# Kernel tuning notes

Hardware: AMD Instinct MI355X
Metric: run time of the kernel (lower is better)

## Reference

```python
"""One inference step (DEPTH layers) of a hybrid causal decoder for two request groups sharing weights.

Layer (post-norm, DeepNorm residual scaling, alpha=(2*DEPTH)^(1/4)):
  h = x @ w_in + b_in, columns split into [conv value | conv gate | pool input]
  head group A (Conformer conv, 8 heads x 64 ch): GLU -> causal depthwise conv (width 31) -> per-token group norm -> swish
  head group B (multi-scale pooling, 4 channel groups x 128): trailing mean over 2/4/8/16 positions (cumulative-sum form) minus token,
      per-group linear map, per-channel scale
  x = LN1(alpha*x + concat(A, B) @ w_out)
  x = LN2(alpha*x + CrossAttn(x, memory K/V))      (4 heads x 256 over 256 memory tokens)
  x = LN3(alpha*x + relu(x@w1+b1)^2 @ w2 + b2)

Inputs:
  x_prompt (BATCH, SEQ, D_MODEL), positions 0..SEQ-1
  x_sample (DEC_BATCH, DEC_SEQ, D_MODEL), positions PAST_LEN..PAST_LEN+DEC_SEQ-1
  mem_prompt (BATCH, N_MEM, D_MODEL)
  cache_mem_k, cache_mem_v (DEPTH, DEC_BATCH, N_MEM, X_HEADS, X_HEAD_DIM)
  state_conv (DEPTH, DEC_BATCH, CONV_WIDTH-1, D_CONV)   last 30 depthwise-conv input rows
  state_pool (DEPTH, DEC_BATCH, POOL_CTX, D_POOL)        last 15 pooling input rows
  weights stacked with leading DEPTH axis.
Output tuple:
  (y_prompt (BATCH, SEQ, D_MODEL),
   y_sample (DEC_BATCH, DEC_SEQ, D_MODEL),
   new_mem_k_prompt (DEPTH, BATCH, N_MEM, X_HEADS, X_HEAD_DIM),
   new_mem_v_prompt (DEPTH, BATCH, N_MEM, X_HEADS, X_HEAD_DIM),
   new_conv_prompt (DEPTH, BATCH, CONV_WIDTH-1, D_CONV),
   new_conv_sample (DEPTH, DEC_BATCH, CONV_WIDTH-1, D_CONV),
   new_pool_prompt (DEPTH, BATCH, POOL_CTX, D_POOL),
   new_pool_sample (DEPTH, DEC_BATCH, POOL_CTX, D_POOL))
"""
import jax, jax.numpy as jnp
from jax import lax

D_MODEL = 1024
BATCH = 8
SEQ = 2048
DEPTH = 1
DEC_BATCH = 128
DEC_SEQ = 4
PAST_LEN = 16384

D_CONV = D_MODEL // 2
D_POOL = D_MODEL - D_CONV
D_MIX = D_CONV + D_POOL
CONV_WIDTH = 31
CONV_CTX = CONV_WIDTH - 1
CONV_HEADS = 8
POOL_WINDOWS = (2, 4, 8, 16)
N_POOL_GROUPS = len(POOL_WINDOWS)
POOL_GROUP = D_POOL // N_POOL_GROUPS
POOL_CTX = max(POOL_WINDOWS) - 1
N_MEM = 256
X_HEADS = 4
X_HEAD_DIM = D_MODEL // X_HEADS
D_FF = 4 * D_MODEL
LN_EPS = 1e-5
DN_ALPHA = (2.0 * DEPTH) ** 0.25
DN_BETA = (8.0 * DEPTH) ** -0.25


def layer_norm(x, g, b):
    xf = x.astype(jnp.float32)
    mu = jnp.mean(xf, axis=-1, keepdims=True)
    var = jnp.mean(jnp.square(xf - mu), axis=-1, keepdims=True)
    y = (xf - mu) * lax.rsqrt(var + LN_EPS)
    return (y * g.astype(jnp.float32) + b.astype(jnp.float32)).astype(x.dtype)


def group_norm_tokens(x, g, b):
    B, T, C = x.shape
    xf = x.astype(jnp.float32).reshape(B, T, CONV_HEADS, C // CONV_HEADS)
    mu = jnp.mean(xf, axis=-1, keepdims=True)
    var = jnp.mean(jnp.square(xf - mu), axis=-1, keepdims=True)
    y = ((xf - mu) * lax.rsqrt(var + LN_EPS)).reshape(B, T, C)
    return (y * g.astype(jnp.float32) + b.astype(jnp.float32)).astype(x.dtype)


def conv_branch(u, ctx, conv_w, conv_b, gn_g, gn_b):
    u_ext = jnp.concatenate([ctx.astype(u.dtype), u], axis=1)
    y = lax.conv_general_dilated(
        u_ext, conv_w[:, None, :].astype(u.dtype), window_strides=(1,), padding="VALID",
        dimension_numbers=("NWC", "WIO", "NWC"), feature_group_count=D_CONV)
    y = group_norm_tokens(y + conv_b, gn_g, gn_b)
    return jax.nn.silu(y), u_ext[:, -CONV_CTX:]


def pool_branch(p, ctx, pos0, pool_w, pool_scale):
    B, T, _ = p.shape
    p_ext = jnp.concatenate([ctx.astype(p.dtype), p], axis=1)
    L = p_ext.shape[1]
    pf = p_ext.astype(jnp.float32).reshape(B, L, N_POOL_GROUPS, POOL_GROUP)
    csum = jnp.cumsum(pf, axis=1)
    pos = pos0 + jnp.arange(T)
    means = []
    for gi, w in enumerate(POOL_WINDOWS):
        c = csum[:, :, gi]
        c_shift = jnp.pad(c, ((0, 0), (w, 0), (0, 0)))[:, :L]
        win_sum = (c - c_shift)[:, POOL_CTX:]
        count = jnp.minimum(pos + 1, w).astype(jnp.float32)[None, :, None]
        means.append(win_sum / count)
    mean = jnp.stack(means, axis=2)
    delta = (mean - pf[:, POOL_CTX:]).astype(p.dtype)
    mixed = jnp.einsum("btgc,gcd->btgd", delta, pool_w).reshape(B, T, D_POOL)
    return mixed * pool_scale, p_ext[:, -POOL_CTX:]


def mem_kv(mem, xk_w, xv_w):
    B, M, _ = mem.shape
    k = (mem @ xk_w).reshape(B, M, X_HEADS, X_HEAD_DIM)
    v = (mem @ xv_w).reshape(B, M, X_HEADS, X_HEAD_DIM)
    return k, v


def cross_attn(x, k, v, xq_w, xo_w):
    B, T, _ = x.shape
    q = (x @ xq_w).reshape(B, T, X_HEADS, X_HEAD_DIM)
    s = jnp.einsum("bthd,bmhd->bhtm", q, k.astype(q.dtype)).astype(jnp.float32) * (X_HEAD_DIM ** -0.5)
    a = jax.nn.softmax(s, axis=-1).astype(x.dtype)
    o = jnp.einsum("bhtm,bmhd->bthd", a, v.astype(x.dtype)).reshape(B, T, D_MODEL)
    return o @ xo_w


def decoder_layer(x, conv_ctx, pool_ctx, mem_k, mem_v, pos0,
                  w_in, b_in, conv_w, conv_b, gn_g, gn_b, pool_w, pool_scale, w_out,
                  ln1_g, ln1_b, xq_w, xo_w, ln2_g, ln2_b, w1, b1, w2, b2, ln3_g, ln3_b):
    h = x @ w_in + b_in
    a, g, p = jnp.split(h, [D_CONV, 2 * D_CONV], axis=-1)
    u = a * jax.nn.sigmoid(g)
    o_conv, conv_new = conv_branch(u, conv_ctx, conv_w, conv_b, gn_g, gn_b)
    o_pool, pool_new = pool_branch(p, pool_ctx, pos0, pool_w, pool_scale)
    mix = jnp.concatenate([o_conv, o_pool], axis=-1) @ w_out
    x = layer_norm(DN_ALPHA * x + mix, ln1_g, ln1_b)
    x = layer_norm(DN_ALPHA * x + cross_attn(x, mem_k, mem_v, xq_w, xo_w), ln2_g, ln2_b)
    f = jnp.square(jax.nn.relu(x @ w1 + b1)) @ w2 + b2
    x = layer_norm(DN_ALPHA * x + f, ln3_g, ln3_b)
    return x, conv_new, pool_new


def setup_inputs(seed: int = 0) -> dict:
    key = jax.random.key(seed)
    ks = iter(jax.random.split(key, 40))
    nrm = lambda shape, scale: jax.random.normal(next(ks), shape, jnp.float32) * scale
    d_in = 2 * D_CONV + D_POOL
    return {
        "x_prompt": nrm((BATCH, SEQ, D_MODEL), 1.0),
        "x_sample": nrm((DEC_BATCH, DEC_SEQ, D_MODEL), 1.0),
        "mem_prompt": nrm((BATCH, N_MEM, D_MODEL), 1.0),
        "cache_mem_k": nrm((DEPTH, DEC_BATCH, N_MEM, X_HEADS, X_HEAD_DIM), 1.0),
        "cache_mem_v": nrm((DEPTH, DEC_BATCH, N_MEM, X_HEADS, X_HEAD_DIM), DN_BETA),
        "state_conv": nrm((DEPTH, DEC_BATCH, CONV_CTX, D_CONV), 0.5),
        "state_pool": nrm((DEPTH, DEC_BATCH, POOL_CTX, D_POOL), 1.0),
        "w_in": nrm((DEPTH, D_MODEL, d_in), D_MODEL ** -0.5),
        "b_in": nrm((DEPTH, d_in), 0.02),
        "conv_w": nrm((DEPTH, CONV_WIDTH, D_CONV), CONV_WIDTH ** -0.5),
        "conv_b": nrm((DEPTH, D_CONV), 0.02),
        "gn_g": 1.0 + nrm((DEPTH, D_CONV), 0.02),
        "gn_b": nrm((DEPTH, D_CONV), 0.02),
        "pool_w": nrm((DEPTH, N_POOL_GROUPS, POOL_GROUP, POOL_GROUP), POOL_GROUP ** -0.5),
        "pool_scale": 1.0 + nrm((DEPTH, D_POOL), 0.1),
        "w_out": nrm((DEPTH, D_MIX, D_MODEL), D_MIX ** -0.5 * DN_BETA),
        "ln1_g": 1.0 + nrm((DEPTH, D_MODEL), 0.02),
        "ln1_b": nrm((DEPTH, D_MODEL), 0.02),
        "xq_w": nrm((DEPTH, D_MODEL, D_MODEL), D_MODEL ** -0.5),
        "xk_w": nrm((DEPTH, D_MODEL, D_MODEL), D_MODEL ** -0.5),
        "xv_w": nrm((DEPTH, D_MODEL, D_MODEL), D_MODEL ** -0.5 * DN_BETA),
        "xo_w": nrm((DEPTH, D_MODEL, D_MODEL), D_MODEL ** -0.5 * DN_BETA),
        "ln2_g": 1.0 + nrm((DEPTH, D_MODEL), 0.02),
        "ln2_b": nrm((DEPTH, D_MODEL), 0.02),
        "w1": nrm((DEPTH, D_MODEL, D_FF), D_MODEL ** -0.5),
        "b1": nrm((DEPTH, D_FF), 0.02),
        "w2": nrm((DEPTH, D_FF, D_MODEL), D_FF ** -0.5 * DN_BETA),
        "b2": nrm((DEPTH, D_MODEL), 0.02),
        "ln3_g": 1.0 + nrm((DEPTH, D_MODEL), 0.02),
        "ln3_b": nrm((DEPTH, D_MODEL), 0.02),
    }


def reference(x_prompt, x_sample, mem_prompt, cache_mem_k, cache_mem_v, state_conv, state_pool,
              w_in, b_in, conv_w, conv_b, gn_g, gn_b, pool_w, pool_scale, w_out,
              ln1_g, ln1_b, xq_w, xk_w, xv_w, xo_w, ln2_g, ln2_b, w1, b1, w2, b2, ln3_g, ln3_b):
    n_prompt = x_prompt.shape[0]
    hp, hs = x_prompt, x_sample
    mk_p, mv_p, conv_p, conv_s, pool_p, pool_s = [], [], [], [], [], []
    for l in range(DEPTH):
        lw = (w_in[l], b_in[l], conv_w[l], conv_b[l], gn_g[l], gn_b[l], pool_w[l], pool_scale[l],
              w_out[l], ln1_g[l], ln1_b[l], xq_w[l], xo_w[l], ln2_g[l], ln2_b[l],
              w1[l], b1[l], w2[l], b2[l], ln3_g[l], ln3_b[l])
        k_p, v_p = mem_kv(mem_prompt, xk_w[l], xv_w[l])
        hp, c_p, q_p = decoder_layer(
            hp, jnp.zeros((n_prompt, CONV_CTX, D_CONV), hp.dtype),
            jnp.zeros((n_prompt, POOL_CTX, D_POOL), hp.dtype), k_p, v_p, 0, *lw)
        hs, c_s, q_s = decoder_layer(
            hs, state_conv[l], state_pool[l], cache_mem_k[l], cache_mem_v[l], PAST_LEN, *lw)
        mk_p.append(k_p)
        mv_p.append(v_p)
        conv_p.append(c_p)
        conv_s.append(c_s)
        pool_p.append(q_p)
        pool_s.append(q_s)
    return (hp, hs, jnp.stack(mk_p), jnp.stack(mv_p), jnp.stack(conv_p), jnp.stack(conv_s),
            jnp.stack(pool_p), jnp.stack(pool_s))
```

## Files before the change

kernel.hip:

```cpp
#include <hip/hip_runtime.h>
#include <hip/hip_cooperative_groups.h>
#include <cstdio>
#include <cstdint>
namespace cg = cooperative_groups;
namespace pg8 {
#define PG8_LAS __attribute__((address_space(3)))
typedef unsigned short bf16_t;
typedef short bf16x8 __attribute__((ext_vector_type(8)));
typedef float f32x4 __attribute__((ext_vector_type(4)));
typedef unsigned u32x4 __attribute__((ext_vector_type(4)));
constexpr int BM = 256, BK = 64, HALF = 128, HTB = HALF * BK * 2  , STAGE_BYTES = 8 * HTB, NXCD = 8, WGM = 8;

__host__ __device__ __forceinline__ int lds_byte(int r, int c) { const int st = (r >> 4) * 2 + (c >> 5), rr = r & 15, cc = c & 31, ob = rr * 64 + cc * 2; return st * 1024 + (ob ^ (((ob >> 9) & 1) << 5)); }
__host__ __device__ __forceinline__ void stage_rc(int b, int& R, int& C) { const int st = b / 1024, sb = b % 1024, swz = sb ^ (((sb >> 9) & 1) << 5); R = (st >> 1) * 16 + swz / 64; C = (st & 1) * 32 + (swz % 64) / 2; }
__host__ __device__ __forceinline__ int perm32(int rho) { const int n = rho >> 4, i = rho & 15; return 8 * (i >> 2) + 4 * n + (i & 3); }

struct Unit { int pm, pn; };
struct Gemm { const bf16_t* A; const bf16_t* Bt; int M, N, K; };

struct StaticOrder {
    int nM, nN, nwg, G, c;
    __host__ __device__ void init(int M, int N, int G_, int c_) { nM = M / BM; nN = N / BM; nwg = nM * nN; G = G_; c = c_; }
    __host__ __device__ bool next(int i, Unit& u) const {
        const long L = (long)i * G + c; if (L >= nwg) return false;
// ... 504 lines not shown
                    }
                if (HAS_STATS) {
                    sum += __shfl_xor(sum, 16); sum += __shfl_xor(sum, 32); sq += __shfl_xor(sq, 16); sq += __shfl_xor(sq, 32);
                    if (fq == 0) { atomicAdd(st + 2 * row, sum); atomicAdd(st + 2 * row + 1, sq); }
                }
            }
    }
};
template <int ACT  , bool HAS_BIAS>
struct EpiFold {
    static constexpr bool PERM = true, AFTER_DRAIN = false;
    bf16_t* O; int ldc; const float* stp; const float* c1; const float* c2; const float* bias; float scale;
    __device__ __forceinline__ void operator()(const f32x4 (&acc)[2][2][4][2], const Unit& u, int wr, int wc, int fr, int fq) const {
        const int colb = u.pn * 256 + 32 * wc + 8 * fq;
        f32x4 c1v[2][2], c2v[2][2];
#pragma unroll
        for (int bj = 0; bj < 2; ++bj)
#pragma unroll
            for (int n = 0; n < 2; ++n) { const int col = colb + 128 * bj + 4 * n; c1v[bj][n] = *(const f32x4*)(c1 + col); c2v[bj][n] = *(const f32x4*)(c2 + col);
                if (HAS_BIAS) c2v[bj][n] = c2v[bj][n] + *(const f32x4*)(bias + col); }
#pragma unroll
        for (int ai = 0; ai < 2; ++ai)
#pragma unroll
            for (int m = 0; m < 4; ++m) {
                const int row = u.pm * 256 + ai * 128 + wr * 64 + m * 16 + fr;
                const f32x2v s2 = *(const f32x2v*)(stp + 2 * row); const float mu = s2.x * (1.0f / DM); const float rs = rsqrtf(fmaxf(s2.y * (1.0f / DM) - mu * mu, 0.f) + LN_EPS);
#pragma unroll
                for (int bj = 0; bj < 2; ++bj) {
                    f32x4 v0 = (acc[ai][bj][m][0] - c1v[bj][0] * mu) * rs + c2v[bj][0], v1 = (acc[ai][bj][m][1] - c1v[bj][1] * mu) * rs + c2v[bj][1];
                    if (ACT == 1) {
#pragma unroll
                        for (int e = 0; e < 4; ++e) { const float a = fmaxf(v0[e], 0.f), c = fmaxf(v1[e], 0.f); v0[e] = a * a; v1[e] = c * c; }
                    }
                    v0 = v0 * scale; v1 = v1 * scale;
                    u32x4 w; w.x = pk2(v0[0], v0[1]); w.y = pk2(v0[2], v0[3]); w.z = pk2(v1[0], v1[1]); w.w = pk2(v1[2], v1[3]);
                    *(u32x4*)(O + (size_t)row * ldc + colb + 128 * bj) = w;
                }
            }
    }
};

constexpr int SG_STRIDE = 528, SG_BOFF = 64 * SG_STRIDE;
template <class Epi>
__device__ __forceinline__ void small_gemm_phase(LAS unsigned char* lds, const bf16_t* A, const bf16_t* Bt, int K, int ld, int ncol64, const Epi& E, int first, int nblk, int bid, int tid) {
    const int lane = tid & 63, wid = tid >> 6, fr = lane & 15, fq = lane >> 4, mt = wid >> 1, nh = wid & 1;
    const int ub = bid - first; if (ub < 0 || ub >= nblk) return;
    const int nch = K >> 8;
    for (int u = ub; u < 8 * ncol64; u += nblk) {
        const int rt = u & 7, ct = u >> 3;
        const int row0 = NPT + 64 * rt, col0 = 64 * ct;
        u32x4 ra[4], rb[4];
#define SG_LOAD(kc) do { _Pragma("unroll") for (int i_ = 0; i_ < 4; ++i_) { const int idx_ = tid + 512 * i_; \
            ra[i_] = *(const u32x4*)(A + (size_t)(row0 + (idx_ >> 5)) * ld + (kc) * 256 + (idx_ & 31) * 8); rb[i_] = *(const u32x4*)(Bt + (size_t)(col0 + (idx_ >> 5)) * ld + (kc) * 256 + (idx_ & 31) * 8); } } while (0)
        SG_LOAD(0);
        f32x4 acc0 = {0.f, 0.f, 0.f, 0.f}, acc1 = {0.f, 0.f, 0.f, 0.f};
        const LAS unsigned char* apl = lds + (16 * mt + fr) * SG_STRIDE + 16 * fq;
        const LAS unsigned char* bpl = lds + SG_BOFF + (32 * nh + fr) * SG_STRIDE + 16 * fq;
#pragma unroll 1
        for (int kc = 0; kc < nch; ++kc) {
            __syncthreads();
#pragma unroll
            for (int i = 0; i < 4; ++i) { const int idx = tid + 512 * i; *(LAS u32x4*)(lds + (idx >> 5) * SG_STRIDE + (idx & 31) * 16) = ra[i]; *(LAS u32x4*)(lds + SG_BOFF + (idx >> 5) * SG_STRIDE + (idx & 31) * 16) = rb[i]; }
            if (kc + 1 < nch) SG_LOAD(kc + 1);
            __syncthreads();
#pragma unroll
            for (int s8 = 0; s8 < 8; ++s8) {
                const bf16x8 a = *(const LAS bf16x8*)(apl + s8 * 64), b0 = *(const LAS bf16x8*)(bpl + s8 * 64), b1 = *(const LAS bf16x8*)(bpl + 16 * SG_STRIDE + s8 * 64);
                acc0 = __builtin_amdgcn_mfma_f32_16x16x32_bf16(b0, a, acc0, 0, 0, 0);
                acc1 = __builtin_amdgcn_mfma_f32_16x16x32_bf16(b1, a, acc1, 0, 0, 0);
            }
        }
#undef SG_LOAD
        E(row0 + 16 * mt + fr, col0 + 32 * nh, fq, acc0, acc1);
    }
    __syncthreads();
}
struct SmallIn {
    const float* b_in; bf16_t* U; bf16_t* P; float* out;
    __device__ __forceinline__ void operator()(int row, int colb, int fq, f32x4 acc0, f32x4 acc1) const {
        const int s = row - NPT;
        if (colb < 1024) {
            const int ch = 16 * (colb >> 5) + 4 * fq;
            const f32x4 av = acc0 + *(const f32x4*)(b_in + ch), gv = acc1 + *(const f32x4*)(b_in + 512 + ch); f32x4 uv;
#pragma unroll
            for (int e = 0; e < 4; ++e) uv[e] = av[e] * fsigmoid(gv[e]);
            u32x2 w; w.x = pk2(uv[0], uv[1]); w.y = pk2(uv[2], uv[3]);
            *(u32x2*)(U + (size_t)row * DC + ch) = w;
            *(f32x4*)(out + OCS + ((size_t)(s >> 2) * 30 + 26 + (s & 3)) * 512 + ch) = uv;
        } else {
#pragma unroll
            for (int t = 0; t < 2; ++t) { const int pc = colb - 1024 + 16 * t + 4 * fq; const f32x4 pv = (t ? acc1 : acc0) + *(const f32x4*)(b_in + 1024 + pc);
                u32x2 w; w.x = pk2(pv[0], pv[1]); w.y = pk2(pv[2], pv[3]);
                *(u32x2*)(P + (size_t)row * DC + pc) = w;
                *(f32x4*)(out + OPS + ((size_t)(s >> 2) * 15 + 11 + (s & 3)) * 512 + pc) = pv; }
        }
    }
};
template <int MODE, bool HAS_F32, bool HAS_BF, bool HAS_STATS, bool HAS_BIAS>
struct SmallRes {
    const bf16_t* xb; const float* stp; const float* g; const float* b;
    float* Rout; bf16_t* Rb; float* st; const float* bias;
    __device__ __forceinline__ void operator()(int row, int colb, int fq, f32x4 acc0, f32x4 acc1) const {
        float mu = 0.f, rs = 1.f;
        if (MODE == 1) { const f32x2v s2 = *(const f32x2v*)(stp + 2 * row); mu = s2.x * (1.0f / DM); rs = rsqrtf(fmaxf(s2.y * (1.0f / DM) - mu * mu, 0.f) + LN_EPS); }
        const bf16_t* xrow = xb + (size_t)row * DM;
        float sum = 0.f, sq = 0.f;
#pragma unroll
        for (int t = 0; t < 2; ++t) { const int col = colb + 16 * t + 4 * fq;
            const u32x2 xw = *(const u32x2*)(xrow + col); f32x4 xv = {bflo(xw.x), bfhi(xw.x), bflo(xw.y), bfhi(xw.y)};
            if (MODE == 1) xv = (xv - mu) * rs * *(const f32x4*)(g + col) + *(const f32x4*)(b + col);
            f32x4 r = xv * DN_ALPHA + (t ? acc1 : acc0);
            if (HAS_BIAS) r = r + *(const f32x4*)(bias + col);
            if (HAS_F32) *(f32x4*)(Rout + (size_t)row * DM + col) = r;
            if (HAS_BF) { u32x2 w; w.x = pk2(r[0], r[1]); w.y = pk2(r[2], r[3]); *(u32x2*)(Rb + (size_t)row * DM + col) = w; }
            if (HAS_STATS) { sum += (r[0] + r[1]) + (r[2] + r[3]); sq += (r[0] * r[0] + r[1] * r[1]) + (r[2] * r[2] + r[3] * r[3]); } }
        if (HAS_STATS) {
            sum += __shfl_xor(sum, 16); sum += __shfl_xor(sum, 32); sq += __shfl_xor(sq, 16); sq += __shfl_xor(sq, 32);
            if (fq == 0) { atomicAdd(st + 2 * row, sum); atomicAdd(st + 2 * row + 1, sq); }
        }
    }
};
template <int ACT, bool HAS_BIAS>
struct SmallFold {
    bf16_t* O; int ldc; const float* stp; const float* c1; const float* c2; const float* bias; float scale;
    __device__ __forceinline__ void operator()(int row, int colb, int fq, f32x4 acc0, f32x4 acc1) const {
        const f32x2v s2 = *(const f32x2v*)(stp + 2 * row); const float mu = s2.x * (1.0f / DM); const float rs = rsqrtf(fmaxf(s2.y * (1.0f / DM) - mu * mu, 0.f) + LN_EPS);
#pragma unroll
        for (int t = 0; t < 2; ++t) { const int col = colb + 16 * t + 4 * fq;
            f32x4 c2v = *(const f32x4*)(c2 + col); if (HAS_BIAS) c2v = c2v + *(const f32x4*)(bias + col);
            f32x4 v = ((t ? acc1 : acc0) - *(const f32x4*)(c1 + col) * mu) * rs + c2v;
            if (ACT == 1) {
#pragma unroll
                for (int e = 0; e < 4; ++e) { const float a = fmaxf(v[e], 0.f); v[e] = a * a; }
            }
            v = v * scale;
            u32x2 w; w.x = pk2(v[0], v[1]); w.y = pk2(v[2], v[3]);
            *(u32x2*)(O + (size_t)row * ldc + col) = w; }
    }
};

__device__ __forceinline__ void gn_swish_store(float v0, float v1, f32x2v gg, f32x2v gb, unsigned* dst) {
    float s = v0 + v1;
#pragma unroll
    for (int o = 1; o < 32; o <<= 1) s += __shfl_xor(s, o);
    const float mean = s * (1.0f / 64.0f); const float d0 = v0 - mean, d1 = v1 - mean;
    float q = d0 * d0 + d1 * d1;
#pragma unroll
    for (int o = 1; o < 32; o <<= 1) q += __shfl_xor(q, o);
    const float rstd = rsqrtf(q * (1.0f / 64.0f) + LN_EPS);
    float y0 = d0 * rstd * gg.x + gb.x, y1 = d1 * rstd * gg.y + gb.y;
    y0 = y0 * fsigmoid(y0); y1 = y1 * fsigmoid(y1);
    *dst = pk2(y0, y1);
}
__device__ __forceinline__ void mixer_prompt_run(const Args& p, int run, int c2) {
    const int b = run >> 7, t0 = (run & 127) * 16;
    const unsigned* U32 = (const unsigned*)p.U(); const unsigned* P32 = (const unsigned*)p.P(); unsigned* M32 = (unsigned*)p.MIX();
    const size_t rowb = (size_t)b * SEQ;
    {
        unsigned pin[31];
#pragma unroll
        for (int i = 0; i < 31; ++i) { const int t = t0 - 15 + i; const unsigned v = P32[(rowb + (t >= 0 ? t : 0)) * 256 + c2]; pin[i] = (t >= 0) ? v : 0u; }
        const int w = 2 << (c2 >> 6);
#pragma unroll
        for (int t = 0; t < 16; ++t) { float s0 = 0.f, s1 = 0.f;
#pragma unroll
            for (int i = 0; i < 16; ++i) { const unsigned v = (i < w) ? pin[15 + t - i] : 0u; s0 += bflo(v); s1 += bfhi(v); }
            const float cnt = (float)min(t0 + t + 1, w); const unsigned cur = pin[15 + t];
            M32[(rowb + t0 + t) * 512 + 256 + c2] = pk2(s0 / cnt - bflo(cur), s1 / cnt - bfhi(cur)); }
    }
    asm volatile("" ::: "memory");
    {
        float w0[31], w1[31];
#pragma unroll
        for (int j = 0; j < 31; ++j) { const f32x2v w = *(const f32x2v*)(p.conv_w() + j * 512 + 2 * c2); w0[j] = w.x; w1[j] = w.y; }
        const f32x2v cb = *(const f32x2v*)(p.conv_b() + 2 * c2);
        const f32x2v gg = *(const f32x2v*)(p.gn_g() + 2 * c2), gb = *(const f32x2v*)(p.gn_b() + 2 * c2);
#pragma unroll 1
        for (int hh = 0; hh < 2; ++hh) {
            float a0[8], a1[8];
#pragma unroll
            for (int t = 0; t < 8; ++t) { a0[t] = cb.x; a1[t] = cb.y; }
#pragma unroll
            for (int i = 0; i < 38; ++i) {
                const int ti = t0 + 8 * hh - 30 + i; unsigned v = U32[(rowb + (ti >= 0 ? ti : 0)) * 256 + c2]; v = (ti >= 0) ? v : 0u; const float x0 = bflo(v), x1 = bfhi(v);
#pragma unroll
                for (int t = 0; t < 8; ++t) { const int j = i - t; if (j >= 0 && j <= 30) { a0[t] = fmaf(w0[j], x0, a0[t]); a1[t] = fmaf(w1[j], x1, a1[t]); } }
                if ((i & 7) == 7) asm volatile("" ::: "memory");
            }
#pragma unroll
            for (int t = 0; t < 8; ++t) gn_swish_store(a0[t], a1[t], gg, gb, M32 + (rowb + t0 + 8 * hh + t) * 512 + c2);
            asm volatile("" ::: "memory");
        }
    }
}
__device__ __forceinline__ void mixer_sample_run(const Args& p, int sb, int c2) {
    const unsigned* U32 = (const unsigned*)p.U(); const unsigned* P32 = (const unsigned*)p.P(); unsigned* M32 = (unsigned*)p.MIX();
    const size_t rowb = (size_t)NPT + (size_t)sb * DECS;
    {
        float w0[31], w1[31];
#pragma unroll
        for (int j = 0; j < 31; ++j) { const f32x2v w = *(const f32x2v*)(p.conv_w() + j * 512 + 2 * c2); w0[j] = w.x; w1[j] = w.y; }
        const f32x2v cb = *(const f32x2v*)(p.conv_b() + 2 * c2);
        float a0[4], a1[4];
#pragma unroll
        for (int t = 0; t < 4; ++t) { a0[t] = cb.x; a1[t] = cb.y; }
#pragma unroll
        for (int i = 0; i < 34; ++i) {
            float x0, x1;
            if (i < 30) { const f32x2v v = *(const f32x2v*)(p.state_conv() + ((size_t)sb * 30 + i) * 512 + 2 * c2); x0 = v.x; x1 = v.y; }
            else { const unsigned v = U32[(rowb + (i - 30)) * 256 + c2]; x0 = bflo(v); x1 = bfhi(v); }
#pragma unroll
            for (int t = 0; t < 4; ++t) { const int j = i - t; if (j >= 0 && j <= 30) { a0[t] = fmaf(w0[j], x0, a0[t]); a1[t] = fmaf(w1[j], x1, a1[t]); } }
        }
        const f32x2v gg = *(const f32x2v*)(p.gn_g() + 2 * c2), gb = *(const f32x2v*)(p.gn_b() + 2 * c2);
#pragma unroll
        for (int t = 0; t < 4; ++t) gn_swish_store(a0[t], a1[t], gg, gb, M32 + (rowb + t) * 512 + c2);
    }
    {
        float q0[19], q1[19];
#pragma unroll
        for (int i = 0; i < 15; ++i) { const f32x2v v = *(const f32x2v*)(p.state_pool() + ((size_t)sb * 15 + i) * 512 + 2 * c2); q0[i] = v.x; q1[i] = v.y; }
#pragma unroll
        for (int t = 0; t < 4; ++t) { const unsigned v = P32[(rowb + t) * 256 + c2]; q0[15 + t] = bflo(v); q1[15 + t] = bfhi(v); }
        const int w = 2 << (c2 >> 6); const float cnt = (float)w;
#pragma unroll
        for (int t = 0; t < 4; ++t) { float s0 = 0.f, s1 = 0.f;
#pragma unroll
            for (int i = 0; i < 16; ++i) { if (i < w) { s0 += q0[15 + t - i]; s1 += q1[15 + t - i]; } }
            M32[(rowb + t) * 512 + 256 + c2] = pk2(s0 / cnt - q0[15 + t], s1 / cnt - q1[15 + t]); }
    }
}
__device__ __forceinline__ void p2_mixer(const Args& p, int G, int bid, int tid) {
    const int half = __builtin_amdgcn_readfirstlane(tid >> 8), c2 = tid & 255;
    for (int it = bid; it < 512 + 64; it += G) {
        if (it < 512) mixer_prompt_run(p, 2 * it + half, c2);
        else mixer_sample_run(p, 2 * (it - 512) + half, c2);
    }
}

#define MFMA32(a, b, c) __builtin_amdgcn_mfma_f32_32x32x16_bf16((a), (b), (c), 0, 0, 0)
constexpr int AT_STRIDE = 528;
__device__ __forceinline__ void attn_prompt_unit(const Args& p, LAS unsigned char* lds, int unit, int tid) {
    const int lane = tid & 63, wid = tid >> 6, r = lane & 31, hi = lane >> 5;
    const int b = unit >> 5, h = (unit >> 3) & 3, qb = unit & 7;
    const size_t qrow = (size_t)b * SEQ + qb * 256 + wid * 32 + r;
    bf16x8 qf[8];
    LAS bf16x8* qlds = (LAS bf16x8*)(lds + 17408 + wid * 8192) + lane;
    { const bf16_t* qp = p.Q() + qrow * DM + h * 256 + 8 * hi;
#pragma unroll
      for (int ks = 0; ks < 8; ++ks) qf[ks] = *(const bf16x8*)(qp + ks * 16);
#pragma unroll
      for (int ks = 0; ks < 8; ++ks) qlds[ks * 64] = *(const bf16x8*)(qp + (8 + ks) * 16); }
    const bf16_t* kbase = p.KB() + (size_t)(b * NMEM) * DM + h * 256;
    const bf16_t* vbase = p.VT() + (size_t)((b * 4 + h) * 256) * 256;
    u32x4 stg[2];
    f32x16 st[8];
#pragma unroll
    for (int t = 0; t < 8; ++t)
#pragma unroll
        for (int i = 0; i < 16; ++i) st[t][i] = 0.f;
#define AT_LOADK(kt) do { _Pragma("unroll") for (int i_ = 0; i_ < 2; ++i_) { const int idx_ = tid + 512 * i_; stg[i_] = *(const u32x4*)(kbase + (size_t)((kt) * 32 + (idx_ >> 5)) * DM + (idx_ & 31) * 8); } } while (0)
#define AT_LOADV(dt) do { _Pragma("unroll") for (int i_ = 0; i_ < 2; ++i_) { const int idx_ = tid + 512 * i_; stg[i_] = *(const u32x4*)(vbase + (size_t)((dt) * 32 + (idx_ >> 5)) * 256 + (idx_ & 31) * 8); } } while (0)
#define AT_WRITE() do { _Pragma("unroll") for (int i_ = 0; i_ < 2; ++i_) { const int idx_ = tid + 512 * i_; *(LAS u32x4*)(lds + (idx_ >> 5) * AT_STRIDE + (idx_ & 31) * 16) = stg[i_]; } } while (0)
    AT_LOADK(0);
#pragma unroll
    for (int kt = 0; kt < 8; ++kt) {
        __syncthreads();
        AT_WRITE();
        if (kt < 7) AT_LOADK(kt + 1); else AT_LOADV(0);
        __syncthreads();
        const LAS unsigned char* ap = lds + r * AT_STRIDE + hi * 16;
#pragma unroll
        for (int ks = 0; ks < 8; ++ks) { const bf16x8 a = *(const LAS bf16x8*)(ap + ks * 32); st[kt] = MFMA32(a, qf[ks], st[kt]); }
#pragma unroll
        for (int ks = 0; ks < 8; ++ks) { const bf16x8 a = *(const LAS bf16x8*)(ap + (8 + ks) * 32); const bf16x8 qb8 = qlds[ks * 64]; st[kt] = MFMA32(a, qb8, st[kt]); }
    }
    float mx = -3.0e38f;
#pragma unroll
    for (int t = 0; t < 8; ++t)
#pragma unroll
        for (int i = 0; i < 16; ++i) mx = fmaxf(mx, st[t][i]);
    mx = fmaxf(mx, __shfl_xor(mx, 32));
    float sum = 0.f;
#pragma unroll
    for (int t = 0; t < 8; ++t)
#pragma unroll
        for (int i = 0; i < 16; ++i) { const float e = __expf(st[t][i] - mx); st[t][i] = e; sum += e; }
    sum += __shfl_xor(sum, 32);
    const float inv = 1.0f / sum;
    bf16x8 pf[16];
#pragma unroll
    for (int t = 0; t < 8; ++t)
#pragma unroll
        for (int s = 0; s < 2; ++s) { u32x4 w; w.x = pk2(st[t][8 * s + 0], st[t][8 * s + 1]); w.y = pk2(st[t][8 * s + 2], st[t][8 * s + 3]); w.z = pk2(st[t][8 * s + 4], st[t][8 * s + 5]); w.w = pk2(st[t][8 * s + 6], st[t][8 * s + 7]);
            pf[2 * t + s] = __builtin_bit_cast(bf16x8, w); }
    bf16_t* orow = p.O() + qrow * DM + h * 256;
#pragma unroll
    for (int dt = 0; dt < 8; ++dt) {
        __syncthreads();
        AT_WRITE();
        if (dt < 7) AT_LOADV(dt + 1);
        __syncthreads();
        f32x16 o;
#pragma unroll
        for (int i = 0; i < 16; ++i) o[i] = 0.f;
        const LAS unsigned char* ap = lds + r * AT_STRIDE + hi * 8;
#pragma unroll
        for (int s16 = 0; s16 < 16; ++s16) { const s16x4 lo = *(const LAS s16x4*)(ap + s16 * 32), hh = *(const LAS s16x4*)(ap + s16 * 32 + 16);
            const bf16x8 a = __builtin_shufflevector(lo, hh, 0, 1, 2, 3, 4, 5, 6, 7); o = MFMA32(a, pf[s16], o); }
#pragma unroll
        for (int g4 = 0; g4 < 4; ++g4) { const int d = dt * 32 + 8 * g4 + 4 * hi;
            u32x2 w; w.x = pk2(o[4 * g4 + 0] * inv, o[4 * g4 + 1] * inv); w.y = pk2(o[4 * g4 + 2] * inv, o[4 * g4 + 3] * inv);
            *(u32x2*)(orow + d) = w; }
    }
    __syncthreads();
#undef AT_LOADK
#undef AT_LOADV
#undef AT_WRITE
}
__device__ __forceinline__ void attn_sample_unit(const Args& p, LAS unsigned char* lds, int unit, int tid) {
    const int lane = tid & 63, wid = tid >> 6;
    const int sb = unit >> 2, h = unit & 3;
    LAS float* S = (LAS float*)lds;
    LAS float* RED = (LAS float*)(lds + 4096);
    const size_t row0 = (size_t)NPT + (size_t)sb * DECS;
    f32x4 qv[4];
#pragma unroll
    for (int i = 0; i < 4; ++i) { const u32x2 w = *(const u32x2*)(p.Q() + (row0 + i) * DM + h * 256 + 4 * lane); qv[i] = (f32x4){bflo(w.x), bfhi(w.x), bflo(w.y), bfhi(w.y)}; }
    const float* kp = p.cache_k() + ((size_t)sb * NMEM * 4 + h) * 256 + 4 * lane;
    const float* vp = p.cache_v() + ((size_t)sb * NMEM * 4 + h) * 256 + 4 * lane;
    const int qi = ((lane & 1) << 1) | ((lane >> 1) & 1);
    f32x4 kv[8], kn[8];
#pragma unroll
    for (int j = 0; j < 8; ++j) kv[j] = *(const f32x4*)(kp + (size_t)(wid * 32 + j) * DM);
#pragma unroll 1
    for (int kk = 0; kk < 4; ++kk) {
        if (kk < 3) {
#pragma unroll
            for (int j = 0; j < 8; ++j) kn[j] = *(const f32x4*)(kp + (size_t)(wid * 32 + (kk + 1) * 8 + j) * DM);
        }
#pragma unroll
        for (int j = 0; j < 8; ++j) {
            float d[4];
#pragma unroll
            for (int i = 0; i < 4; ++i) d[i] = (kv[j][0] * qv[i][0] + kv[j][1] * qv[i][1]) + (kv[j][2] * qv[i][2] + kv[j][3] * qv[i][3]);
            const bool o1 = lane & 1, o2 = lane & 2;
            float k0 = o1 ? d[2] : d[0], k1 = o1 ? d[3] : d[1]; const float s0 = o1 ? d[0] : d[2], s1 = o1 ? d[1] : d[3];
            k0 += __shfl_xor(s0, 1); k1 += __shfl_xor(s1, 1);
            float kq = o2 ? k1 : k0; const float sq = o2 ? k0 : k1;
            kq += __shfl_xor(sq, 2);
            kq += __shfl_xor(kq, 4); kq += __shfl_xor(kq, 8); kq += __shfl_xor(kq, 16); kq += __shfl_xor(kq, 32);
            if (lane < 4) S[(wid * 32 + kk * 8 + j) * 4 + qi] = kq;
        }
#pragma unroll
        for (int j = 0; j < 8; ++j) kv[j] = kn[j];
    }
#pragma unroll
    for (int j = 0; j < 8; ++j) kv[j] = *(const f32x4*)(vp + (size_t)(wid * 32 + j) * DM);
    __syncthreads();
    if (wid < 4) {
        float s[4]; float mx = -3.0e38f;
#pragma unroll
        for (int j = 0; j < 4; ++j) { s[j] = S[(lane + 64 * j) * 4 + wid]; mx = fmaxf(mx, s[j]); }
        mx = wave_max(mx); float sum = 0.f;
#pragma unroll
        for (int j = 0; j < 4; ++j) { s[j] = __expf(s[j] - mx); sum += s[j]; }
        sum = wave_sum(sum); const float inv = 1.0f / sum;
#pragma unroll
        for (int j = 0; j < 4; ++j) S[(lane + 64 * j) * 4 + wid] = s[j] * inv;
    }
    __syncthreads();
    f32x4 acc[4];
#pragma unroll
    for (int i = 0; i < 4; ++i) acc[i] = (f32x4){0.f, 0.f, 0.f, 0.f};
#pragma unroll 1
    for (int kk = 0; kk < 4; ++kk) {
        if (kk < 3) {
#pragma unroll
            for (int j = 0; j < 8; ++j) kn[j] = *(const f32x4*)(vp + (size_t)(wid * 32 + (kk + 1) * 8 + j) * DM);
        }
#pragma unroll
        for (int j = 0; j < 8; ++j) { const f32x4 pv = *(const LAS f32x4*)(S + (wid * 32 + kk * 8 + j) * 4);
#pragma unroll
            for (int i = 0; i < 4; ++i) acc[i] = acc[i] + kv[j] * pv[i]; }
#pragma unroll
        for (int j = 0; j < 8; ++j) kv[j] = kn[j];
    }
#pragma unroll
    for (int i = 0; i < 4; ++i) *(LAS f32x4*)(RED + (wid * 4 + i) * 256 + 4 * lane) = acc[i];
    __syncthreads();
    { const int i = tid >> 7, d = (tid & 127) * 2; float o0 = 0.f, o1 = 0.f;
#pragma unroll
      for (int w = 0; w < 8; ++w) { const f32x2v v = *(const LAS f32x2v*)(RED + (w * 4 + i) * 256 + d); o0 += v.x; o1 += v.y; }
      *(unsigned*)(p.O() + (row0 + i) * DM + h * 256 + d) = pk2(o0, o1); }
    __syncthreads();
}
__device__ __forceinline__ void p5_attention(const Args& p, LAS unsigned char* lds, int G, int bid, int tid) {
    const int vcu = (G % 8 == 0) ? (bid % 8) * (G / 8) + bid / 8 : bid;
    if (vcu & 1) { for (int u = vcu; u < DECB * 4; u += G) attn_sample_unit(p, lds, u, tid); }
    for (int u = vcu; u < NBATCH * 4 * 8; u += G) attn_prompt_unit(p, lds, u, tid);
    if (!(vcu & 1)) { for (int u = vcu; u < DECB * 4; u += G) attn_sample_unit(p, lds, u, tid); }
}

__device__ __forceinline__ void p9_ln3(const Args& p, int G, int bid, int tid) {
    const int lane = tid & 63, gw = bid * 8 + (tid >> 6), NGW = G * 8;
    f32x4 g4[4], b4[4];
#pragma unroll
    for (int j = 0; j < 4; ++j) { g4[j] = ((const f32x4*)p.ln3_g())[lane + 64 * j]; b4[j] = ((const f32x4*)p.ln3_b())[lane + 64 * j]; }
    for (int m = gw; m < MT; m += NGW) {
        const f32x4* xi = (const f32x4*)(p.R1() + (size_t)m * DM) + lane; f32x4* xr = (f32x4*)(p.out() + OY + (size_t)m * DM) + lane;
        f32x4 v[4]; float s = 0.f;
#pragma unroll
        for (int j = 0; j < 4; ++j) { v[j] = xi[64 * j]; s += (v[j].x + v[j].y) + (v[j].z + v[j].w); }
        const float mean = wave_sum(s) * (1.0f / DM); float s2 = 0.f;
#pragma unroll
        for (int j = 0; j < 4; ++j) { v[j] = v[j] - mean; s2 += (v[j].x * v[j].x + v[j].y * v[j].y) + (v[j].z * v[j].z + v[j].w * v[j].w); }
        const float rstd = rsqrtf(wave_sum(s2) * (1.0f / DM) + LN_EPS);
#pragma unroll
        for (int j = 0; j < 4; ++j) xr[64 * j] = v[j] * rstd * g4[j] + b4[j];
    }
}

#define GEMM_PHASE(EpiT, E, A_, B_, M_, N_, K_, c_) do { pg8::Gemm g_{A_, B_, M_, N_, K_}; pg8::StaticOrder S_; S_.init(M_, N_, G, c_); \
        pg8::gemm_phase<EpiT, pg8::StaticOrder, true, true>(lds, g_, S_, E); } while (0)

__global__ void __launch_bounds__(512, 2) fwd_megakernel(Args a) {
    extern __shared__ __attribute__((aligned(16))) unsigned char lds_raw[];
    LAS unsigned char* lds = (LAS unsigned char*)lds_raw;
    cg::grid_group grid = cg::this_grid();
    const int tid = threadIdx.x, bid = blockIdx.x, G = gridDim.x;
    const Args& p = a;
    volatile LAS unsigned* misc = (volatile LAS unsigned*)(lds + 131072 + 1024);
    if (tid < 2) misc[tid] = 0u;
    __syncthreads();
    const XcdBarrier bar = xcd_barrier_post((unsigned*)p.ctl() + CW_BAR, misc);
    const int lo = a.ph_lo, hi = a.ph_hi;
#ifndef PH_MASK
#define PH_MASK 0x3ff
#endif
#define IN(k) (((PH_MASK >> (k)) & 1) && lo <= (k) && (k) < hi)
#define SEAM(k) do { if ((k) + 1 < hi) { if ((k) == 0) grid.sync(); else xcd_barrier(bar); } } while (0)

    if (IN(0)) { p0_prologue(p, lds, G, bid, tid); SEAM(0); }
    if (IN(1)) {
        { EpiIn E{p.b_in(), p.U(), p.P(), p.out()}; GEMM_PHASE(EpiIn, E, p.XB(), p.Win_t(), NPT, DIN, DM, bid); }
        { EpiKV E{p.out(), p.KB(), p.VT()}; const int rot = ((NPT / 256) * (DIN / 256)) % G; GEMM_PHASE(EpiKV, E, p.MB(), p.Wkv_t(), MEMROWS, 2 * DM, DM, (bid + G - rot) % G); }
        { SmallIn E{p.b_in(), p.U(), p.P(), p.out()}; small_gemm_phase(lds, p.XB(), p.Win_t(), DM, DM, DIN / 64, E, G - G / 4, G / 4, bid, tid); }
        SEAM(1);
    }
    if (IN(2)) { p2_mixer(p, G, bid, tid); SEAM(2); }
    if (IN(3)) { { typedef EpiRes<0, false, true, true, false> EpiT; EpiT E{p.XB(), nullptr, nullptr, nullptr, nullptr, p.R1B(), p.ctl() + CF_ST1, nullptr};
          GEMM_PHASE(EpiT, E, p.MIX(), p.Wout_t(), NPT, DM, DM, bid); }
        { SmallRes<0, false, true, true, false> E{p.XB(), nullptr, nullptr, nullptr, nullptr, p.R1B(), p.ctl() + CF_ST1, nullptr}; small_gemm_phase(lds, p.MIX(), p.Wout_t(), DM, DM, DM / 64, E, 0, G, bid, tid); }
        SEAM(3); }
    if (IN(4)) { { typedef EpiFold<0, false> EpiT; EpiT E{p.Q(), DM, p.ctl() + CF_ST1, p.ctl() + CF_C1Q, p.ctl() + CF_C2Q, nullptr, 0.0625f};
          GEMM_PHASE(EpiT, E, p.R1B(), p.Wq_t(), NPT, DM, DM, bid); }
        { SmallFold<0, false> E{p.Q(), DM, p.ctl() + CF_ST1, p.ctl() + CF_C1Q, p.ctl() + CF_C2Q, nullptr, 0.0625f}; small_gemm_phase(lds, p.R1B(), p.Wq_t(), DM, DM, DM / 64, E, 0, G, bid, tid); }
        SEAM(4); }
    if (IN(5)) { p5_attention(p, lds, G, bid, tid); SEAM(5); }
    if (IN(6)) { { typedef EpiRes<1, false, true, true, false> EpiT; EpiT E{p.R1B(), p.ctl() + CF_ST1, p.ln1_g(), p.ln1_b(), nullptr, p.R2B(), p.ctl() + CF_ST2, nullptr};
          GEMM_PHASE(EpiT, E, p.O(), p.Wo_t(), NPT, DM, DM, bid); }
        { SmallRes<1, false, true, true, false> E{p.R1B(), p.ctl() + CF_ST1, p.ln1_g(), p.ln1_b(), nullptr, p.R2B(), p.ctl() + CF_ST2, nullptr}; small_gemm_phase(lds, p.O(), p.Wo_t(), DM, DM, DM / 64, E, 0, G, bid, tid); }
        SEAM(6); }
    if (IN(7)) { { typedef EpiFold<1, true> EpiT; EpiT E{p.H(), DFF, p.ctl() + CF_ST2, p.ctl() + CF_C1H, p.ctl() + CF_C2H, p.b1(), 1.0f};
          GEMM_PHASE(EpiT, E, p.R2B(), p.W1_t(), NPT, DFF, DM, bid); }
        { SmallFold<1, true> E{p.H(), DFF, p.ctl() + CF_ST2, p.ctl() + CF_C1H, p.ctl() + CF_C2H, p.b1(), 1.0f}; small_gemm_phase(lds, p.R2B(), p.W1_t(), DM, DM, DFF / 64, E, 0, G, bid, tid); }
        SEAM(7); }
    if (IN(8)) { { typedef EpiRes<1, true, false, false, true> EpiT; EpiT E{p.R2B(), p.ctl() + CF_ST2, p.ln2_g(), p.ln2_b(), p.R1(), nullptr, nullptr, p.b2()};
          GEMM_PHASE(EpiT, E, p.H(), p.W2_t(), NPT, DM, DFF, bid); }
        { SmallRes<1, true, false, false, true> E{p.R2B(), p.ctl() + CF_ST2, p.ln2_g(), p.ln2_b(), p.R1(), nullptr, nullptr, p.b2()}; small_gemm_phase(lds, p.H(), p.W2_t(), DFF, DFF, DM / 64, E, 0, G, bid, tid); }
        SEAM(8); }
    if (IN(9)) { p9_ln3(p, G, bid, tid); }
#undef IN
#undef SEAM
}

extern "C" void kernel_launch(void* const* d_in, const int* in_sizes, int n_in, void* d_out, int out_size, void* d_ws, size_t ws_size, hipStream_t stream) {
    static int grid = 0;
    if (grid == 0) {
        if (n_in != 30 || (size_t)out_size != OEND || ws_size < WS_END) { fprintf(stderr, "kernel_launch: unexpected problem shape (n_in %d, out %d, ws %zu)\n", n_in, out_size, ws_size); grid = -1; return; }
        int dev = 0, cus = 0, per_cu = 0;
        if (hipGetDevice(&dev) != hipSuccess || hipDeviceGetAttribute(&cus, hipDeviceAttributeMultiprocessorCount, dev) != hipSuccess) { grid = -1; return; }
        if (hipFuncSetAttribute((const void*)fwd_megakernel, hipFuncAttributeMaxDynamicSharedMemorySize, LDS_BYTES) != hipSuccess) { fprintf(stderr, "kernel_launch: hipFuncSetAttribute failed\n"); grid = -1; return; }
        if (hipOccupancyMaxActiveBlocksPerMultiprocessor(&per_cu, (const void*)fwd_megakernel, 512, LDS_BYTES) != hipSuccess || per_cu < 1) { fprintf(stderr, "kernel_launch: occupancy query failed (%d)\n", per_cu); (void)hipGetLastError(); grid = -1; return; }
        grid = cus * per_cu;
    }
    if (grid < 0) return;
    (void)hipMemsetAsync((char*)d_ws + WS_CTL, 0, CTL_ZERO_BYTES, stream);
    Args a{};
    for (int i = 0; i < 30; ++i) a.in[i] = (const float*)d_in[i];
    a.outp = (float*)d_out; a.ws = (unsigned char*)d_ws;
#if MK_PER_PHASE
#ifndef EXTRA_MASK
#define EXTRA_MASK 0
#endif
    for (int ph = 0; ph < NPHASE; ++ph) { a.ph_lo = ph; a.ph_hi = ph + 1; hipLaunchKernelGGL(fwd_megakernel, dim3(grid), dim3(512), LDS_BYTES, stream, a);
        if ((EXTRA_MASK >> ph) & 1) {
            if (ph == 0) (void)hipMemsetAsync((char*)d_ws + WS_CTL, 0, CTL_ZERO_BYTES, stream);
            if (ph == 3) (void)hipMemsetAsync((char*)d_ws + WS_CTL + CF_ST1 * 4, 0, MT * 8, stream);
            if (ph == 6) (void)hipMemsetAsync((char*)d_ws + WS_CTL + CF_ST2 * 4, 0, MT * 8, stream);
            hipLaunchKernelGGL(fwd_megakernel, dim3(grid), dim3(512), LDS_BYTES, stream, a); } }
#else
    a.ph_lo = 0; a.ph_hi = NPHASE;
    void* args[] = {&a};
    hipError_t e = hipLaunchCooperativeKernel((const void*)fwd_megakernel, dim3(grid), dim3(512), args, LDS_BYTES, stream);
    if (e != hipSuccess) fprintf(stderr, "kernel_launch: cooperative launch failed: %s (grid %d)\n", hipGetErrorString(e), grid);
#endif
}
```

Measured before the change: 782.6 us.

## Specialize pooling per window, vectorize conv FMAs, batch LN3 rows, drop grid sync

Multi-scale pooling in the prompt mixer now uses a running sliding-window sum, with a template specialised per window size and picked through a wave-uniform branch, replacing a 16-tap masked loop per token. The depthwise conv accumulates in packed float2 vectors so the compiler can use packed FMA, and the scheduling barriers are reduced. LN3 processes two rows per wave to overlap their loads. The phase-0 seam now uses the XCD barrier instead of cooperative grid.sync, which would otherwise only run when lo<0. A running sum changes float rounding slightly, and removing grid.sync relies on the XCD barrier being enough for the prologue.

```diff
diff --git a/kernel.hip b/kernel.hip
--- a/kernel.hip
+++ b/kernel.hip
@@ -680,6 +680,19 @@
     y0 = y0 * fsigmoid(y0); y1 = y1 * fsigmoid(y1);
     *dst = pk2(y0, y1);
 }
+__device__ __forceinline__ f32x2v bf2(unsigned v) { return (f32x2v){bflo(v), bfhi(v)}; }
+template <int W>
+__device__ __forceinline__ void pool_prompt_w(const unsigned (&pin)[31], int t0, unsigned* dst  ) {
+    f32x2v s = {0.f, 0.f};
+#pragma unroll
+    for (int i = 0; i < W; ++i) s = s + bf2(pin[15 - i]);
+#pragma unroll
+    for (int t = 0; t < 16; ++t) {
+        if (t > 0) s = s + (bf2(pin[15 + t]) - bf2(pin[15 + t - W]));
+        const float cnt = (float)min(t0 + t + 1, W); const f32x2v cur = bf2(pin[15 + t]);
+        dst[(size_t)t * 512] = pk2(s.x / cnt - cur.x, s.y / cnt - cur.y);
+    }
+}
 __device__ __forceinline__ void mixer_prompt_run(const Args& p, int run, int c2) {
     const int b = run >> 7, t0 = (run & 127) * 16;
     const unsigned* U32 = (const unsigned*)p.U(); const unsigned* P32 = (const unsigned*)p.P(); unsigned* M32 = (unsigned*)p.MIX();
@@ -688,35 +701,31 @@
         unsigned pin[31];
 #pragma unroll
         for (int i = 0; i < 31; ++i) { const int t = t0 - 15 + i; const unsigned v = P32[(rowb + (t >= 0 ? t : 0)) * 256 + c2]; pin[i] = (t >= 0) ? v : 0u; }
-        const int w = 2 << (c2 >> 6);
-#pragma unroll
-        for (int t = 0; t < 16; ++t) { float s0 = 0.f, s1 = 0.f;
-#pragma unroll
-            for (int i = 0; i < 16; ++i) { const unsigned v = (i < w) ? pin[15 + t - i] : 0u; s0 += bflo(v); s1 += bfhi(v); }
-            const float cnt = (float)min(t0 + t + 1, w); const unsigned cur = pin[15 + t];
-            M32[(rowb + t0 + t) * 512 + 256 + c2] = pk2(s0 / cnt - bflo(cur), s1 / cnt - bfhi(cur)); }
+        const int gi = __builtin_amdgcn_readfirstlane(c2 >> 6);
+        unsigned* dst = M32 + (rowb + t0) * 512 + 256 + c2;
+        if (gi == 0) pool_prompt_w<2>(pin, t0, dst); else if (gi == 1) pool_prompt_w<4>(pin, t0, dst); else if (gi == 2) pool_prompt_w<8>(pin, t0, dst); else pool_prompt_w<16>(pin, t0, dst);
     }
     asm volatile("" ::: "memory");
     {
-        float w0[31], w1[31];
-#pragma unroll
-        for (int j = 0; j < 31; ++j) { const f32x2v w = *(const f32x2v*)(p.conv_w() + j * 512 + 2 * c2); w0[j] = w.x; w1[j] = w.y; }
+        f32x2v w[31];
+#pragma unroll
+        for (int j = 0; j < 31; ++j) w[j] = *(const f32x2v*)(p.conv_w() + j * 512 + 2 * c2);
         const f32x2v cb = *(const f32x2v*)(p.conv_b() + 2 * c2);
         const f32x2v gg = *(const f32x2v*)(p.gn_g() + 2 * c2), gb = *(const f32x2v*)(p.gn_b() + 2 * c2);
 #pragma unroll 1
         for (int hh = 0; hh < 2; ++hh) {
-            float a0[8], a1[8];
-#pragma unroll
-            for (int t = 0; t < 8; ++t) { a0[t] = cb.x; a1[t] = cb.y; }
+            f32x2v a[8];
+#pragma unroll
+            for (int t = 0; t < 8; ++t) a[t] = cb;
 #pragma unroll
             for (int i = 0; i < 38; ++i) {
-                const int ti = t0 + 8 * hh - 30 + i; unsigned v = U32[(rowb + (ti >= 0 ? ti : 0)) * 256 + c2]; v = (ti >= 0) ? v : 0u; const float x0 = bflo(v), x1 = bfhi(v);
-#pragma unroll
-                for (int t = 0; t < 8; ++t) { const int j = i - t; if (j >= 0 && j <= 30) { a0[t] = fmaf(w0[j], x0, a0[t]); a1[t] = fmaf(w1[j], x1, a1[t]); } }
-                if ((i & 7) == 7) asm volatile("" ::: "memory");
+                const int ti = t0 + 8 * hh - 30 + i; unsigned v = U32[(rowb + (ti >= 0 ? ti : 0)) * 256 + c2]; v = (ti >= 0) ? v : 0u; const f32x2v x = bf2(v);
+#pragma unroll
+                for (int t = 0; t < 8; ++t) { const int j = i - t; if (j >= 0 && j <= 30) a[t] = w[j] * x + a[t]; }
+                if (i == 18) asm volatile("" ::: "memory");
             }
 #pragma unroll
-            for (int t = 0; t < 8; ++t) gn_swish_store(a0[t], a1[t], gg, gb, M32 + (rowb + t0 + 8 * hh + t) * 512 + c2);
+            for (int t = 0; t < 8; ++t) gn_swish_store(a[t].x, a[t].y, gg, gb, M32 + (rowb + t0 + 8 * hh + t) * 512 + c2);
             asm volatile("" ::: "memory");
         }
     }
@@ -935,17 +944,26 @@
     f32x4 g4[4], b4[4];
 #pragma unroll
     for (int j = 0; j < 4; ++j) { g4[j] = ((const f32x4*)p.ln3_g())[lane + 64 * j]; b4[j] = ((const f32x4*)p.ln3_b())[lane + 64 * j]; }
-    for (int m = gw; m < MT; m += NGW) {
-        const f32x4* xi = (const f32x4*)(p.R1() + (size_t)m * DM) + lane; f32x4* xr = (f32x4*)(p.out() + OY + (size_t)m * DM) + lane;
-        f32x4 v[4]; float s = 0.f;
-#pragma unroll
-        for (int j = 0; j < 4; ++j) { v[j] = xi[64 * j]; s += (v[j].x + v[j].y) + (v[j].z + v[j].w); }
-        const float mean = wave_sum(s) * (1.0f / DM); float s2 = 0.f;
-#pragma unroll
-        for (int j = 0; j < 4; ++j) { v[j] = v[j] - mean; s2 += (v[j].x * v[j].x + v[j].y * v[j].y) + (v[j].z * v[j].z + v[j].w * v[j].w); }
-        const float rstd = rsqrtf(wave_sum(s2) * (1.0f / DM) + LN_EPS);
-#pragma unroll
-        for (int j = 0; j < 4; ++j) xr[64 * j] = v[j] * rstd * g4[j] + b4[j];
+    for (int m0 = gw; m0 < MT; m0 += 2 * NGW) {
+        const int m1 = (m0 + NGW < MT) ? m0 + NGW : m0;
+        const f32x4* xi0 = (const f32x4*)(p.R1() + (size_t)m0 * DM) + lane; const f32x4* xi1 = (const f32x4*)(p.R1() + (size_t)m1 * DM) + lane;
+        f32x4 v[2][4]; float s[2] = {0.f, 0.f};
+#pragma unroll
+        for (int j = 0; j < 4; ++j) { v[0][j] = xi0[64 * j]; v[1][j] = xi1[64 * j]; }
+#pragma unroll
+        for (int q = 0; q < 2; ++q)
+#pragma unroll
+            for (int j = 0; j < 4; ++j) s[q] += (v[q][j].x + v[q][j].y) + (v[q][j].z + v[q][j].w);
+#pragma unroll
+        for (int q = 0; q < 2; ++q) {
+            const float mean = wave_sum(s[q]) * (1.0f / DM); float s2 = 0.f;
+#pragma unroll
+            for (int j = 0; j < 4; ++j) { v[q][j] = v[q][j] - mean; s2 += (v[q][j].x * v[q][j].x + v[q][j].y * v[q][j].y) + (v[q][j].z * v[q][j].z + v[q][j].w * v[q][j].w); }
+            const float rstd = rsqrtf(wave_sum(s2) * (1.0f / DM) + LN_EPS);
+            f32x4* xr = (f32x4*)(p.out() + OY + (size_t)(q ? m1 : m0) * DM) + lane;
+#pragma unroll
+            for (int j = 0; j < 4; ++j) xr[64 * j] = v[q][j] * rstd * g4[j] + b4[j];
+        }
     }
 }
 
@@ -967,7 +985,8 @@
 #define PH_MASK 0x3ff
 #endif
 #define IN(k) (((PH_MASK >> (k)) & 1) && lo <= (k) && (k) < hi)
-#define SEAM(k) do { if ((k) + 1 < hi) { if ((k) == 0) grid.sync(); else xcd_barrier(bar); } } while (0)
+#define SEAM(k) do { if ((k) + 1 < hi) xcd_barrier(bar); } while (0)
+    if (lo < 0) grid.sync();
 
     if (IN(0)) { p0_prologue(p, lds, G, bid, tid); SEAM(0); }
     if (IN(1)) {
```

Result: faster. 756.9 us (-3.3%).
